# Optimization experiments

Hardware: AMD Instinct MI355X
Metric: run time of the kernel (lower is better)

Reference implementation:

```python
"""Hybrid diffusion / flow-matching backbone: 4 interleaved layers over latent tokens with a context prefix.

Layer i uses token mixer (i mod 2): 0 = Conformer convolution module, 1 = differential attention
(2-D axial rotary on latent tokens). Every layer is followed by a dense SwiGLU FFN. All sub-layers are
pre-RMSNorm + adaLN (shift, scale, gate) modulated: latent tokens by c, context tokens by c_ctx,
through the same per-layer linear map. Context tokens share all trunk weights, read only context tokens;
latent queries attend in one softmax to all latent keys plus all context keys.

Inputs:  x (BATCH, SEQ, D_MODEL), c (BATCH, D_MODEL), ctx (BATCH, CTX_LEN, D_MODEL), c_ctx (D_MODEL,),
         plus stacked per-layer parameters.
Output:  latent stream (BATCH, SEQ, D_MODEL) after the final RMSNorm.
"""
import math
import jax, jax.numpy as jnp
from jax import lax

D_MODEL = 1024
BATCH = 8
SEQ = 2048
DEPTH = 4

GRID_W = 64
CTX_LEN = 256
N_MIXERS = 2
N_CONV_LAYERS = (DEPTH + N_MIXERS - 1) // N_MIXERS
N_ATTN_LAYERS = DEPTH // N_MIXERS
CONV_WIDTH = 31
QK_HEAD_DIM = 64
V_HEAD_DIM = 2 * QK_HEAD_DIM
ATTN_HEADS = D_MODEL // V_HEAD_DIM
ROT_AXIS_DIM = QK_HEAD_DIM // 2
ROPE_BASE = 10000.0
Q_BLOCK = 128
FFN_HIDDEN = ((-(-8 * D_MODEL // 3) + 255) // 256) * 256
N_MOD = 6
EPS = 1e-6


def _rmsnorm(x, g):
    xf = x.astype(jnp.float32)
    y = xf * lax.rsqrt(jnp.mean(xf * xf, axis=-1, keepdims=True) + EPS)
    return (y * g.astype(jnp.float32)).astype(x.dtype)


def _layernorm(x, g, b):
    xf = x.astype(jnp.float32)
    mu = jnp.mean(xf, axis=-1, keepdims=True)
    var = jnp.mean(jnp.square(xf - mu), axis=-1, keepdims=True)
    y = (xf - mu) * lax.rsqrt(var + EPS)
    return (y * g.astype(jnp.float32) + b.astype(jnp.float32)).astype(x.dtype)


def _modulate(h, shift, scale):
    return h * (1 + scale) + shift


def _axial_rope_tables(rows, dtype):
    row = jnp.repeat(jnp.arange(rows, dtype=jnp.float32), GRID_W)
    col = jnp.tile(jnp.arange(GRID_W, dtype=jnp.float32), rows)
    inv = ROPE_BASE ** (-2.0 * jnp.arange(ROT_AXIS_DIM // 2, dtype=jnp.float32) / ROT_AXIS_DIM)
    ang_r = row[:, None] * inv[None, :]
    ang_c = col[:, None] * inv[None, :]
    ang = jnp.concatenate([ang_r, ang_r, ang_c, ang_c], axis=-1)
    return jnp.cos(ang).astype(dtype), jnp.sin(ang).astype(dtype)


def _apply_rope(x, cos, sin):
    xs = x.reshape(x.shape[:-1] + (2, 2, ROT_AXIS_DIM // 2))
    rot = jnp.stack([-xs[..., 1, :], xs[..., 0, :]], axis=-2).reshape(x.shape)
    c = cos[None, :, None, None, :]
    s = sin[None, :, None, None, :]
    return x * c + rot * s


def _conv_module(h, pw1_w, pw1_b, dw_w, dw_b, ln_g, ln_b, pw2_w, pw2_b):
    u = h @ pw1_w + pw1_b
    a, g = jnp.split(u, 2, axis=-1)
    u = a * jax.nn.sigmoid(g)
    u = lax.conv_general_dilated(
        u, dw_w[:, None, :].astype(u.dtype), window_strides=(1,),
        padding=[(CONV_WIDTH // 2, CONV_WIDTH // 2)],
        dimension_numbers=('NWC', 'WIO', 'NWC'),
        feature_group_count=D_MODEL) + dw_b
    u = jax.nn.silu(_layernorm(u, ln_g, ln_b))
    return u @ pw2_w + pw2_b


def _qkv(h, w_qkv):
    B, L, _ = h.shape
    q, k, v = jnp.split(h @ w_qkv, 3, axis=-1)
    q = q.reshape(B, L, ATTN_HEADS, 2, QK_HEAD_DIM)
    k = k.reshape(B, L, ATTN_HEADS, 2, QK_HEAD_DIM)
    v = v.reshape(B, L, ATTN_HEADS, V_HEAD_DIM)
    return q, k, v


def _diff_core(q, k, v, lam):
    s = jnp.einsum('bqhrd,bkhrd->bhrqk', q, k, preferred_element_type=jnp.float32)
    p = jax.nn.softmax(s * (1.0 / math.sqrt(QK_HEAD_DIM)), axis=-1)
    a = p[:, :, 0] - lam * p[:, :, 1]
    return jnp.einsum('bhqk,bkhe->bqhe', a.astype(v.dtype), v)


def _diff_attention(n_lat, n_ctx, w_qkv, lam_vec, subln_g, w_o, lam_init, cos, sin, with_ctx):
    B, L, _ = n_lat.shape
    q_l, k_l, v_l = _qkv(n_lat, w_qkv)
    q_c, k_c, v_c = _qkv(n_ctx, w_qkv)
    q_l = _apply_rope(q_l, cos, sin)
    k_l = _apply_rope(k_l, cos, sin)
    lv = lam_vec.astype(jnp.float32)
    lam = jnp.exp(jnp.dot(lv[0], lv[1])) - jnp.exp(jnp.dot(lv[2], lv[3])) + lam_init
    k_all = jnp.concatenate([k_c, k_l], axis=1)
    v_all = jnp.concatenate([v_c, v_l], axis=1)
    nb = L // Q_BLOCK
    qb = jnp.swapaxes(q_l.reshape(B, nb, Q_BLOCK, ATTN_HEADS, 2, QK_HEAD_DIM), 0, 1)
    ob = lax.map(lambda qblk: _diff_core(qblk, k_all, v_all, lam), qb)
    o_l = jnp.swapaxes(ob, 0, 1).reshape(B, L, ATTN_HEADS, V_HEAD_DIM)
    o_l = (_rmsnorm(o_l, subln_g) * (1.0 - lam_init)).reshape(B, L, D_MODEL) @ w_o
    if not with_ctx:
        return o_l, None
    o_c = _diff_core(q_c, k_c, v_c, lam)
    o_c = (_rmsnorm(o_c, subln_g) * (1.0 - lam_init)).reshape(B, n_ctx.shape[1], D_MODEL) @ w_o
    return o_l, o_c


def _swiglu(h, w_in, w_out):
    g, u = jnp.split(h @ w_in, 2, axis=-1)
    return (jax.nn.silu(g) * u) @ w_out


def setup_inputs(seed: int = 0) -> dict:
    key = jax.random.key(seed)
    ks = jax.random.split(key, 22)
    D = D_MODEL

    def nrm(k, shape, scale):
        return jax.random.normal(k, shape, jnp.float32) * scale

    return {
        'x': nrm(ks[0], (BATCH, SEQ, D), 1.0),
        'c': nrm(ks[1], (BATCH, D), 1.0),
        'ctx': nrm(ks[2], (BATCH, CTX_LEN, D), 1.0),
        'c_ctx': nrm(ks[3], (D,), 1.0),
        'mod_w': nrm(ks[4], (DEPTH, D, N_MOD * D), 0.5 * D ** -0.5),
        'mod_b': nrm(ks[5], (DEPTH, N_MOD * D), 0.02),
        'norm_g': 1.0 + nrm(ks[6], (DEPTH, 2, D), 0.02),
        'conv_pw1_w': nrm(ks[7], (N_CONV_LAYERS, D, 2 * D), D ** -0.5),
        'conv_pw1_b': nrm(ks[8], (N_CONV_LAYERS, 2 * D), 0.02),
        'conv_dw_w': nrm(ks[9], (N_CONV_LAYERS, CONV_WIDTH, D), CONV_WIDTH ** -0.5),
        'conv_dw_b': nrm(ks[10], (N_CONV_LAYERS, D), 0.02),
        'conv_ln_g': 1.0 + nrm(ks[11], (N_CONV_LAYERS, D), 0.02),
        'conv_ln_b': nrm(ks[12], (N_CONV_LAYERS, D), 0.02),
        'conv_pw2_w': nrm(ks[13], (N_CONV_LAYERS, D, D), D ** -0.5),
        'conv_pw2_b': nrm(ks[14], (N_CONV_LAYERS, D), 0.02),
        'attn_w_qkv': nrm(ks[15], (N_ATTN_LAYERS, D, 3 * D), D ** -0.5),
        'attn_lambda': nrm(ks[16], (N_ATTN_LAYERS, 4, QK_HEAD_DIM), 0.1),
        'attn_subln_g': 1.0 + nrm(ks[17], (N_ATTN_LAYERS, V_HEAD_DIM), 0.02),
        'attn_w_o': nrm(ks[18], (N_ATTN_LAYERS, D, D), D ** -0.5),
        'ffn_w_in': nrm(ks[19], (DEPTH, D, 2 * FFN_HIDDEN), D ** -0.5),
        'ffn_w_out': nrm(ks[20], (DEPTH, FFN_HIDDEN, D), FFN_HIDDEN ** -0.5),
        'final_g': 1.0 + nrm(ks[21], (D,), 0.02),
    }


def reference(x, c, ctx, c_ctx, mod_w, mod_b, norm_g,
              conv_pw1_w, conv_pw1_b, conv_dw_w, conv_dw_b, conv_ln_g, conv_ln_b, conv_pw2_w, conv_pw2_b,
              attn_w_qkv, attn_lambda, attn_subln_g, attn_w_o,
              ffn_w_in, ffn_w_out, final_g):
    L = x.shape[1]
    ROWS = L // GRID_W
    cos, sin = _axial_rope_tables(ROWS, x.dtype)
    s_lat = jax.nn.silu(c)
    s_ctx = jax.nn.silu(c_ctx)
    h_lat, h_ctx = x, ctx
    for i in range(DEPTH):
        with_ctx = i < DEPTH - 1
        m_l = jnp.split((s_lat @ mod_w[i] + mod_b[i])[:, None, :], N_MOD, axis=-1)
        m_c = jnp.split((s_ctx @ mod_w[i] + mod_b[i])[None, None, :], N_MOD, axis=-1)
        n_l = _modulate(_rmsnorm(h_lat, norm_g[i, 0]), m_l[0], m_l[1])
        n_c = _modulate(_rmsnorm(h_ctx, norm_g[i, 0]), m_c[0], m_c[1])
        j = i // N_MIXERS
        if i % N_MIXERS == 0:
            cp = (conv_pw1_w[j], conv_pw1_b[j], conv_dw_w[j], conv_dw_b[j],
                  conv_ln_g[j], conv_ln_b[j], conv_pw2_w[j], conv_pw2_b[j])
            y_l = _conv_module(n_l, *cp)
            y_c = _conv_module(n_c, *cp) if with_ctx else None
        else:
            lam_init = 0.8 - 0.6 * math.exp(-0.3 * i)
            y_l, y_c = _diff_attention(n_l, n_c, attn_w_qkv[j], attn_lambda[j], attn_subln_g[j],
                                       attn_w_o[j], lam_init, cos, sin, with_ctx)
        h_lat = h_lat + m_l[2] * y_l
        f_l = _modulate(_rmsnorm(h_lat, norm_g[i, 1]), m_l[3], m_l[4])
        h_lat = h_lat + m_l[5] * _swiglu(f_l, ffn_w_in[i], ffn_w_out[i])
        if with_ctx:
            h_ctx = h_ctx + m_c[2] * y_c
            f_c = _modulate(_rmsnorm(h_ctx, norm_g[i, 1]), m_c[3], m_c[4])
            h_ctx = h_ctx + m_c[5] * _swiglu(f_c, ffn_w_in[i], ffn_w_out[i])
    return _rmsnorm(h_lat, final_g)
```

## Files before the change

### kernel.hip

```cpp
#include <hip/hip_runtime.h>
#include <hip/hip_cooperative_groups.h>
#include <cstdio>
namespace cg = cooperative_groups;

#ifndef DUP_FLAG
#define DUP_FLAG 0
#endif
#ifndef MULTI_LAUNCH
#define MULTI_LAUNCH 0
#endif

typedef unsigned short u16;
using bf16x8 = __attribute__((ext_vector_type(8))) short;
using f32x4 = __attribute__((ext_vector_type(4))) float;
using u32x4 = __attribute__((ext_vector_type(4))) unsigned;

constexpr int D = 1024, NB = 8, SEQ = 2048, CTX = 256, DEPTH = 4;
constexpr int TL = NB * SEQ;
constexpr int TCX = NB * CTX;
constexpr int T = TL + TCX;
constexpr int FH = 2816;
constexpr int KEYS = CTX + SEQ;
constexpr int NPH = 2 + 7 * DEPTH;
constexpr float EPS = 1e-6f;

constexpr size_t al256(size_t x) { return (x + 255) & ~(size_t)255; }
constexpr size_t OFF_WPW1 = 0;
constexpr size_t OFF_WPW2 = OFF_WPW1 + al256((size_t)2 * 2048 * 1024 * 2);
constexpr size_t OFF_WQKV = OFF_WPW2 + al256((size_t)2 * 1024 * 1024 * 2);
constexpr size_t OFF_WO = OFF_WQKV + al256((size_t)2 * 3072 * 1024 * 2);
constexpr size_t OFF_WFIN = OFF_WO + al256((size_t)2 * 1024 * 1024 * 2);
constexpr size_t OFF_WFOUT = OFF_WFIN + al256((size_t)4 * 5632 * 1024 * 2);
constexpr size_t OFF_H = OFF_WFOUT + al256((size_t)4 * 1024 * FH * 2);
constexpr size_t OFF_NBUF = OFF_H + al256((size_t)T * 1024 * 4);
constexpr size_t OFF_BIG = OFF_NBUF + al256((size_t)T * 1024 * 2);
constexpr size_t OFF_VBUF = OFF_BIG + al256((size_t)T * 3072 * 2);
constexpr size_t OFF_MODV = OFF_VBUF + al256((size_t)T * 1024 * 2);
constexpr size_t OFF_ROPE = OFF_MODV + al256((size_t)4 * 9 * 6144 * 4);
constexpr size_t WS_NEED = OFF_ROPE + al256((size_t)1024 * 8);

struct Params {
  const float* in[22];
  float* outp;
  char* ws;
  __device__ __forceinline__ const float* x() const { return in[0]; }
  __device__ __forceinline__ const float* c() const { return in[1]; }
  __device__ __forceinline__ const float* ctx() const { return in[2]; }
  __device__ __forceinline__ const float* c_ctx() const { return in[3]; }
  __device__ __forceinline__ const float* mod_w() const { return in[4]; }
  __device__ __forceinline__ const float* mod_b() const { return in[5]; }
  __device__ __forceinline__ const float* norm_g() const { return in[6]; }
  __device__ __forceinline__ const float* pw1_w() const { return in[7]; }
  __device__ __forceinline__ const float* pw1_b() const { return in[8]; }
  __device__ __forceinline__ const float* dw_w() const { return in[9]; }
  __device__ __forceinline__ const float* dw_b() const { return in[10]; }
  __device__ __forceinline__ const float* ln_g() const { return in[11]; }
  __device__ __forceinline__ const float* ln_b() const { return in[12]; }
  __device__ __forceinline__ const float* pw2_w() const { return in[13]; }
  __device__ __forceinline__ const float* pw2_b() const { return in[14]; }
  __device__ __forceinline__ const float* wqkv() const { return in[15]; }
  __device__ __forceinline__ const float* lam() const { return in[16]; }
  __device__ __forceinline__ const float* subln() const { return in[17]; }
  __device__ __forceinline__ const float* wo() const { return in[18]; }
  __device__ __forceinline__ const float* ffn_in() const { return in[19]; }
  __device__ __forceinline__ const float* ffn_out() const { return in[20]; }
  __device__ __forceinline__ const float* final_g() const { return in[21]; }
  __device__ __forceinline__ float* out() const { return outp; }
  __device__ __forceinline__ u16* w_pw1() const { return (u16*)(ws + OFF_WPW1); }
  __device__ __forceinline__ u16* w_pw2() const { return (u16*)(ws + OFF_WPW2); }
  __device__ __forceinline__ u16* w_qkv() const { return (u16*)(ws + OFF_WQKV); }
  __device__ __forceinline__ u16* w_o() const { return (u16*)(ws + OFF_WO); }
  __device__ __forceinline__ u16* w_fin() const { return (u16*)(ws + OFF_WFIN); }
  __device__ __forceinline__ u16* w_fout() const { return (u16*)(ws + OFF_WFOUT); }
  __device__ __forceinline__ float* h() const { return (float*)(ws + OFF_H); }
  __device__ __forceinline__ u16* nbuf() const { return (u16*)(ws + OFF_NBUF); }
  __device__ __forceinline__ u16* big() const { return (u16*)(ws + OFF_BIG); }
  __device__ __forceinline__ u16* vbuf() const { return (u16*)(ws + OFF_VBUF); }
  __device__ __forceinline__ float* modv() const { return (float*)(ws + OFF_MODV); }
  __device__ __forceinline__ float2* rope() const { return (float2*)(ws + OFF_ROPE); }
};

typedef __bf16 bf2v __attribute__((ext_vector_type(2)));
typedef float f2v __attribute__((ext_vector_type(2)));
__device__ __forceinline__ unsigned pack2(float a, float b) {
  f2v v = {a, b};
  bf2v r = __builtin_convertvector(v, bf2v);
  return *(unsigned*)&r;
}
__device__ __forceinline__ u16 f2bf(float f) { return (u16)(pack2(f, 0.f) & 0xffffu); }
__device__ __forceinline__ float bf2f(unsigned v) { return __uint_as_float(v << 16); }
__device__ __forceinline__ int tile_off(int row, int chunk) { return row * 128 + (((chunk ^ row) & 7) << 4); }
__device__ __forceinline__ float fexp2(float x) { return __builtin_amdgcn_exp2f(x); }
__device__ __forceinline__ float sigmoidf_(float x) { return __builtin_amdgcn_rcpf(1.f + __expf(-x)); }

__device__ __forceinline__ int otid() { int t = threadIdx.x; asm volatile("" : "+v"(t)); return t; }

struct WDesc { const float* sp; u16* dp; int N, K; };
__device__ __forceinline__ WDesc wconv_decode(const Params& p, int item, int tid) {
  int K, N, half = 0, tpl, ntN, base;
  const float* src; u16* dst;
  if (item < 1024)      { base = 0;    K = 1024; N = 2048; half = 1024; tpl = 512;  ntN = 32; src = p.pw1_w();  dst = p.w_pw1(); }
  else if (item < 1536) { base = 1024; K = 1024; N = 1024;              tpl = 256;  ntN = 16; src = p.pw2_w();  dst = p.w_pw2(); }
  else if (item < 3072) { base = 1536; K = 1024; N = 3072;              tpl = 768;  ntN = 48; src = p.wqkv();   dst = p.w_qkv(); }
  else if (item < 3584) { base = 3072; K = 1024; N = 1024;              tpl = 256;  ntN = 16; src = p.wo();     dst = p.w_o(); }
  else if (item < 9216) { base = 3584; K = 1024; N = 5632; half = 2816; tpl = 1408; ntN = 88; src = p.ffn_in(); dst = p.w_fin(); }
  else                  { base = 9216; K = 2816; N = 1024;              tpl = 704;  ntN = 16; src = p.ffn_out(); dst = p.w_fout(); }
  const int it = item - base;
  const int l = it / tpl, rem = it % tpl, kt = rem / ntN, nt = rem % ntN;
  src += (size_t)l * K * N; dst += (size_t)l * K * N;
  const int nl = tid & 63, kk0 = tid >> 6;
  const int np = nt * 64 + nl;
  int sc = np;
  if (half) { int blk = np >> 5, w = np & 31; sc = blk * 16 + (w & 15) + ((w >> 4) ? half : 0); }
  WDesc d;
  d.sp = src + (size_t)(kt * 64 + kk0) * N + sc;
  d.dp = dst + (size_t)(nt * 64 + (tid >> 2)) * K + kt * 64 + (tid & 3) * 16;
  d.N = N; d.K = K;
  return d;
}

__device__ void wconv_loop(const Params& p, char* smem) {
  float* tl = (float*)smem;
  const int tid = otid();
  const int nl = tid & 63, kk0 = tid >> 6, nl2 = tid >> 2, kq = tid & 3;
  int item = blockIdx.x;
  if (item >= 12032) return;
  float v[16];
  WDesc d = wconv_decode(p, item, tid);
#pragma unroll
  for (int i = 0; i < 16; ++i) v[i] = d.sp[(size_t)(4 * i) * d.N];
  for (; item < 12032; item += gridDim.x) {
#pragma unroll
    for (int i = 0; i < 16; ++i) tl[(kk0 + 4 * i) * 65 + nl] = v[i];
    u16* dp = d.dp;
    const int nxt = item + gridDim.x;
    if (nxt < 12032) {
      d = wconv_decode(p, nxt, tid);
#pragma unroll
      for (int i = 0; i < 16; ++i) v[i] = d.sp[(size_t)(4 * i) * d.N];
    }
    __syncthreads();
    unsigned pk[8];
#pragma unroll
    for (int e = 0; e < 8; ++e) pk[e] = pack2(tl[(kq * 16 + 2 * e) * 65 + nl2], tl[(kq * 16 + 2 * e + 1) * 65 + nl2]);
    ((uint4*)dp)[0] = make_uint4(pk[0], pk[1], pk[2], pk[3]);
    ((uint4*)dp)[1] = make_uint4(pk[4], pk[5], pk[6], pk[7]);
    __syncthreads();
  }
}

__device__ void prologue_phase(const Params& p, char* smem) {
  const int tid = otid(), wid = tid >> 6, lane = tid & 63;
  if (blockIdx.x < 384) {
    float* s = (float*)smem;
    float* red = (float*)(smem + 36864);
    for (int idx = tid; idx < 9 * 1024; idx += 256) {
      int r = idx >> 10, k = idx & 1023;
      float cv = r < 8 ? p.c()[r * 1024 + k] : p.c_ctx()[k];
      s[idx] = cv * sigmoidf_(cv);
    }
    __syncthreads();
    for (int item = blockIdx.x; item < 384; item += gridDim.x) {
      int i = item / 96, cgp = item % 96;
      float a[9];
#pragma unroll
      for (int r = 0; r < 9; ++r) a[r] = 0.f;
      const float* wp = p.mod_w() + ((size_t)i * 1024 + wid * 256) * 6144 + cgp * 64 + lane;
#pragma unroll 4
      for (int k4 = 0; k4 < 256; k4 += 4) {
        float w0 = wp[(size_t)(k4 + 0) * 6144], w1 = wp[(size_t)(k4 + 1) * 6144];
        float w2 = wp[(size_t)(k4 + 2) * 6144], w3 = wp[(size_t)(k4 + 3) * 6144];
#pragma unroll
        for (int r = 0; r < 9; ++r) {
          float4 sv = *(const float4*)&s[r * 1024 + wid * 256 + k4];
          a[r] += sv.x * w0 + sv.y * w1 + sv.z * w2 + sv.w * w3;
        }
      }
#pragma unroll
      for (int r = 0; r < 9; ++r) red[(wid * 9 + r) * 64 + lane] = a[r];
      __syncthreads();
      for (int idx = tid; idx < 9 * 64; idx += 256) {
        int r = idx >> 6, l = idx & 63;
        float v = red[(0 * 9 + r) * 64 + l] + red[(1 * 9 + r) * 64 + l] + red[(2 * 9 + r) * 64 + l] + red[(3 * 9 + r) * 64 + l];
        v += p.mod_b()[i * 6144 + cgp * 64 + l];
        p.modv()[((size_t)i * 9 + r) * 6144 + cgp * 64 + l] = v;
      }
      __syncthreads();
    }
  }
  if (blockIdx.x == gridDim.x - 1) {
    for (int idx = tid; idx < 1024; idx += 256) {
      int pos = idx >> 4, f = idx & 15;
      float inv = powf(10000.f, -(float)f / 16.f);
      float ang = (float)pos * inv;
      p.rope()[idx] = make_float2(cosf(ang), sinf(ang));
    }
  }
  wconv_loop(p, smem);
  {
    const float4* x4 = (const float4*)p.x(); const float4* c4 = (const float4*)p.ctx(); float4* h4 = (float4*)p.h();
    for (int idx = blockIdx.x * 256 + tid; idx < T * 256; idx += gridDim.x * 256)
      h4[idx] = idx < TL * 256 ? x4[idx] : c4[idx - TL * 256];
  }
}

__device__ void norm_phase(const Params& p, int layer, int which, int M) {
  const int tid = otid(), wid = tid >> 6, lane = tid & 63;
  const float* g = p.norm_g() + (layer * 2 + which) * 1024;
  const int stride = gridDim.x * 4;
  for (int row = blockIdx.x * 4 + wid; row < M; row += 2 * stride) {
    const int rowB = row + stride;
    const bool hasB = rowB < M;
    const int rB = hasB ? rowB : row;
    const float4* hpA = (const float4*)(p.h() + (size_t)row * 1024);
    const float4* hpB = (const float4*)(p.h() + (size_t)rB * 1024);
    float4 va[4], vb[4];
#pragma unroll
    for (int i = 0; i < 4; ++i) { va[i] = hpA[lane + 64 * i]; vb[i] = hpB[lane + 64 * i]; }
    float sa = 0.f, sb = 0.f;
#pragma unroll
    for (int i = 0; i < 4; ++i) {
      sa += va[i].x * va[i].x + va[i].y * va[i].y + va[i].z * va[i].z + va[i].w * va[i].w;
      sb += vb[i].x * vb[i].x + vb[i].y * vb[i].y + vb[i].z * vb[i].z + vb[i].w * vb[i].w;
    }
#pragma unroll
    for (int o = 32; o >= 1; o >>= 1) { sa += __shfl_xor(sa, o); sb += __shfl_xor(sb, o); }
    const float rstdA = rsqrtf(sa * (1.f / 1024.f) + EPS), rstdB = rsqrtf(sb * (1.f / 1024.f) + EPS);
    const int ra = row < TL ? row / SEQ : 8, rb = rB < TL ? rB / SEQ : 8;
    const float* mva = p.modv() + ((size_t)layer * 9 + ra) * 6144;
    const float* mvb = p.modv() + ((size_t)layer * 9 + rb) * 6144;
    const int so = (which ? 3 : 0) * 1024, co = (which ? 4 : 1) * 1024;
    uint2* opA = (uint2*)(p.nbuf() + (size_t)row * 1024);
    uint2* opB = (uint2*)(p.nbuf() + (size_t)rB * 1024);
#pragma unroll
    for (int i = 0; i < 4; ++i) {
      const int c4 = lane + 64 * i;
      const float4 gg = ((const float4*)g)[c4];
      {
        const float4 s4 = ((const float4*)(mva + co))[c4], h4 = ((const float4*)(mva + so))[c4];
        float y0 = va[i].x * rstdA * gg.x * (1.f + s4.x) + h4.x, y1 = va[i].y * rstdA * gg.y * (1.f + s4.y) + h4.y;
        float y2 = va[i].z * rstdA * gg.z * (1.f + s4.z) + h4.z, y3 = va[i].w * rstdA * gg.w * (1.f + s4.w) + h4.w;
        opA[c4] = make_uint2(pack2(y0, y1), pack2(y2, y3));
      }
      if (hasB) {
        const float4 s4 = ((const float4*)(mvb + co))[c4], h4 = ((const float4*)(mvb + so))[c4];
        float y0 = vb[i].x * rstdB * gg.x * (1.f + s4.x) + h4.x, y1 = vb[i].y * rstdB * gg.y * (1.f + s4.y) + h4.y;
        float y2 = vb[i].z * rstdB * gg.z * (1.f + s4.z) + h4.z, y3 = vb[i].w * rstdB * gg.w * (1.f + s4.w) + h4.w;
        opB[c4] = make_uint2(pack2(y0, y1), pack2(y2, y3));
      }
    }
  }
}

__device__ void final_phase(const Params& p) {
  const int tid = otid(), wid = tid >> 6, lane = tid & 63;
  for (int row = blockIdx.x * 4 + wid; row < TL; row += gridDim.x * 4) {
    const float4* hp = (const float4*)(p.h() + (size_t)row * 1024);
    float4 v[4];
    float ss = 0.f;
#pragma unroll
    for (int i = 0; i < 4; ++i) { v[i] = hp[lane + 64 * i]; ss += v[i].x * v[i].x + v[i].y * v[i].y + v[i].z * v[i].z + v[i].w * v[i].w; }
#pragma unroll
    for (int o = 32; o >= 1; o >>= 1) ss += __shfl_xor(ss, o);
    float rstd = rsqrtf(ss * (1.f / 1024.f) + EPS);
    float4* op = (float4*)(p.out() + (size_t)row * 1024);
#pragma unroll
    for (int i = 0; i < 4; ++i) {
      int c4 = lane + 64 * i;
      float4 gg = ((const float4*)p.final_g())[c4];
      float4 ov = make_float4(v[i].x * rstd * gg.x, v[i].y * rstd * gg.y, v[i].z * rstd * gg.z, v[i].w * rstd * gg.w);
      op[c4] = ov;
    }
  }
}

template <int K, int EPI>
__device__ __forceinline__ void gemm_run(const Params& p, const u16* __restrict__ A, const u16* __restrict__ Bt,
                          int Mt, int Nt, int layer, int gidx, const float* __restrict__ bias, char* smem) {
  const int tid = otid(), wid = tid >> 6, lane = tid & 63, wr = wid >> 1, wc = wid & 1, fr = lane & 15, fq = lane >> 4;
  const int xcd = blockIdx.x & 7, rank = blockIdx.x >> 3, rpx = gridDim.x >> 3;
  const int SN = (Nt & 7) == 0 ? 8 : 4, SM = 64 / SN;
  const int nsn = Nt / SN, total_s = (Mt / SM) * nsn;
  const int cq = rank < 64 ? (64 - rank + rpx - 1) / rpx : 0;
  const int nsx = xcd < total_s ? (total_s - xcd + 7) / 8 : 0;
  const int ntile = cq * nsx;
  if (ntile == 0) return;
#define TILE_MN(i_, mt_, nt_)                                              \
  {                                                                        \
    const int si_ = (i_) / cq, qi_ = (i_) - si_ * cq;                      \
    const int sidx_ = xcd + 8 * si_, q_ = rank + rpx * qi_;                \
    const int ms_ = sidx_ / nsn, ns_ = sidx_ - ms_ * nsn;                  \
    mt_ = ms_ * SM + q_ / SN;                                              \
    nt_ = ns_ * SN + q_ % SN;                                              \
  }
  constexpr int nk = K / 64;
  const int lrow = tid >> 3, lc = tid & 7;
  const int toff = lrow * K + lc * 8;
  const int loff = tile_off(lrow, lc);
  const int aoff = tile_off(wr * 64 + fr, fq);
  const int boff = tile_off(wc * 64 + fr, fq);
  u32x4 ra0_0, ra1_0, ra2_0, ra3_0, rb0_0, rb1_0, rb2_0, rb3_0;
  u32x4 ra0_1, ra1_1, ra2_1, ra3_1, rb0_1, rb1_1, rb2_1, rb3_1;
#define GLD(dst, ptr) dst = *(const u32x4*)(ptr)
#define G_LOAD(S, ko)                          \
  GLD(ra0_##S, pa + 0 * 32 * K + (ko));        \
  GLD(ra1_##S, pa + 1 * 32 * K + (ko));        \
  GLD(ra2_##S, pa + 2 * 32 * K + (ko));        \
  GLD(ra3_##S, pa + 3 * 32 * K + (ko));        \
  GLD(rb0_##S, pb + 0 * 32 * K + (ko));        \
  GLD(rb1_##S, pb + 1 * 32 * K + (ko));        \
  GLD(rb2_##S, pb + 2 * 32 * K + (ko));        \
  GLD(rb3_##S, pb + 3 * 32 * K + (ko));
#define VMWAIT(N, S)
#define L_STORE(S, base)                                                \
  *(u32x4*)((base) + loff + 0 * 4096) = ra0_##S;                          \
  *(u32x4*)((base) + loff + 1 * 4096) = ra1_##S;                          \
  *(u32x4*)((base) + loff + 2 * 4096) = ra2_##S;                          \
  *(u32x4*)((base) + loff + 3 * 4096) = ra3_##S;                          \
  *(u32x4*)((base) + 16384 + loff + 0 * 4096) = rb0_##S;                  \
  *(u32x4*)((base) + 16384 + loff + 1 * 4096) = rb1_##S;                  \
  *(u32x4*)((base) + 16384 + loff + 2 * 4096) = rb2_##S;                  \
  *(u32x4*)((base) + 16384 + loff + 3 * 4096) = rb3_##S;
#define MMA_TILE(As_, Bs_)                                                                        \
  __builtin_amdgcn_s_setprio(1);                                                                  \
  _Pragma("unroll") for (int ks = 0; ks < 2; ++ks) {                                              \
    bf16x8 af[4], bfr[4];                                                                         \
    _Pragma("unroll") for (int mi = 0; mi < 4; ++mi) af[mi] = *(const bf16x8*)((As_) + (aoff ^ (ks << 6)) + mi * 2048);  \
    _Pragma("unroll") for (int ni = 0; ni < 4; ++ni) bfr[ni] = *(const bf16x8*)((Bs_) + (boff ^ (ks << 6)) + ni * 2048); \
    _Pragma("unroll") for (int mi = 0; mi < 4; ++mi)                                              \
      _Pragma("unroll") for (int ni = 0; ni < 4; ++ni)                                            \
        acc[mi][ni] = __builtin_amdgcn_mfma_f32_16x16x32_bf16(af[mi], bfr[ni], acc[mi][ni], 0, 0, 0); \
  }                                                                                               \
  __builtin_amdgcn_s_setprio(0);
  int mt, nt;
  TILE_MN(0, mt, nt)
  const u16* pa = A + (size_t)mt * 128 * K + toff;
  const u16* pb = Bt + (size_t)nt * 128 * K + toff;
  G_LOAD(0, 0)
#pragma unroll 1
  for (int ti = 0; ti < ntile; ++ti) {
  const int brow = mt * 128, bcol = nt * 128;
  f32x4 acc[4][4];
#pragma unroll
  for (int i = 0; i < 4; ++i)
#pragma unroll
    for (int j = 0; j < 4; ++j) acc[i][j] = f32x4{0.f, 0.f, 0.f, 0.f};
  L_STORE(0, smem)
  if constexpr (EPI != 1) {
  G_LOAD(1, 64)
  __syncthreads();
#pragma unroll
  for (int kt = 0; kt < nk; kt += 2) {
    if (kt + 2 < nk) { G_LOAD(0, (kt + 2) * 64) }
    __builtin_amdgcn_sched_barrier(0);
    MMA_TILE(smem, smem + 16384)
    __builtin_amdgcn_sched_barrier(0);
    L_STORE(1, smem + 32768)
    __syncthreads();
    if (kt + 3 < nk) { G_LOAD(1, (kt + 3) * 64) }
    __builtin_amdgcn_sched_barrier(0);
    MMA_TILE(smem + 32768, smem + 32768 + 16384)
    __builtin_amdgcn_sched_barrier(0);
    if (kt + 2 < nk) { L_STORE(0, smem) }
    __syncthreads();
  }
  } else {
  __syncthreads();
#pragma unroll 1
  for (int kt = 0; kt < nk; ++kt) {
    const int cur = kt & 1;
    if (kt + 1 < nk) { G_LOAD(0, (kt + 1) * 64) }
    __builtin_amdgcn_sched_barrier(0);
    MMA_TILE(smem + cur * 32768, smem + cur * 32768 + 16384)
    __builtin_amdgcn_sched_barrier(0);
    if (kt + 1 < nk) { L_STORE(0, smem + (cur ^ 1) * 32768) }
    __syncthreads();
  }
  }
  int mt2 = mt, nt2 = nt;
  if (ti + 1 < ntile) {
    TILE_MN(ti + 1, mt2, nt2)
    pa = A + (size_t)mt2 * 128 * K + toff;
    pb = Bt + (size_t)nt2 * 128 * K + toff;
    if constexpr (EPI != 1) { G_LOAD(0, 0) }
  }
  __builtin_amdgcn_sched_barrier(0);
  const int r0 = brow + wr * 64;
  char* stg = smem + wid * 16384;
  if constexpr (EPI == 0 || EPI == 3) {
    const int OW = (EPI == 0) ? 1024 : FH;
    u16* outp = p.big();
    const int jch0 = (bcol + wc * 64) >> 1;
#pragma unroll
    for (int pp = 0; pp < 2; ++pp) {
      float b0 = 0.f, b1 = 0.f;
      if (bias) { b0 = bias[jch0 + pp * 16 + fr]; b1 = bias[1024 + jch0 + pp * 16 + fr]; }
#pragma unroll
      for (int mi = 0; mi < 4; ++mi)
#pragma unroll
        for (int j = 0; j < 4; ++j) {
          float a = acc[mi][2 * pp][j] + b0, g = acc[mi][2 * pp + 1][j] + b1;
          float sg = sigmoidf_(EPI == 0 ? g : a);
          float v = (EPI == 0) ? a * sg : a * sg * g;
          *(u16*)(stg + (mi * 16 + fq * 4 + j) * 80 + (pp * 16 + fr) * 2) = f2bf(v);
        }
    }
    __syncthreads();
#pragma unroll
    for (int it = 0; it < 4; ++it) {
      const int row = it * 16 + (lane >> 2), ch = lane & 3;
      u32x4 val = *(const u32x4*)(stg + row * 80 + ch * 16);
      *(u32x4*)(outp + (size_t)(r0 + row) * OW + jch0 + ch * 8) = val;
    }
    __syncthreads();
  } else if constexpr (EPI == 2) {
    float* sf = (float*)stg;
#pragma unroll
    for (int mi = 0; mi < 4; ++mi)
#pragma unroll
      for (int ni = 0; ni < 4; ++ni)
#pragma unroll
        for (int j = 0; j < 4; ++j) sf[(mi * 16 + fq * 4 + j) * 64 + ((ni ^ fq) << 4) + fr] = acc[mi][ni][j];
    __syncthreads();
    {
      const int r = brow < TL ? brow / SEQ : 8;
      const int c = lane & 15, rsub = lane >> 4;
      const int col0 = bcol + wc * 64 + c * 4;
      const float4 g4 = *(const float4*)(p.modv() + ((size_t)layer * 9 + r) * 6144 + gidx * 1024 + col0);
      float4 b4 = make_float4(0.f, 0.f, 0.f, 0.f);
      if (bias) b4 = *(const float4*)(bias + col0);
      float* hrow = p.h() + (size_t)(r0 + rsub) * 1024 + col0;
      const float* srow = sf + rsub * 64 + (c & 3) * 4;
#pragma unroll 1
      for (int it4 = 0; it4 < 4; ++it4) {
#pragma unroll
        for (int u = 0; u < 4; ++u) {
          const int grp = (c >> 2) ^ u;
          const float4 a4 = *(const float4*)(srow + u * 256 + grp * 16);
          float4* hp = (float4*)(hrow + u * 4096);
          float4 hv = *hp;
          hv.x += g4.x * (a4.x + b4.x); hv.y += g4.y * (a4.y + b4.y); hv.z += g4.z * (a4.z + b4.z); hv.w += g4.w * (a4.w + b4.w);
          *hp = hv;
        }
        hrow += 16 * 1024;
        srow += 16 * 64;
      }
    }
    __syncthreads();
  } else {
    const int region = nt >> 3, hd = nt & 7;
    const bool lat = brow < TL;
    const int b = lat ? brow / SEQ : (brow - TL) / CTX;
    const int kb = lat ? 256 + (r0 - b * SEQ) : (r0 - TL - b * CTX);
    const size_t bh = (size_t)(b * 8 + hd);
    u16* qb = p.big(); u16* kbuf = p.big() + (size_t)T * 1024; u16* vt = p.big() + (size_t)T * 2048;
    if (region < 2) {
      u16* dst = (region == 0 ? qb : kbuf) + ((bh * 2 + wc) * KEYS + kb) * 64;
      const float qs = region == 0 ? 0.125f * 1.44269504088896f : 1.f;
#pragma unroll
      for (int mi = 0; mi < 4; ++mi)
#pragma unroll
        for (int j = 0; j < 4; ++j) {
          int rl = mi * 16 + fq * 4 + j;
          float x0 = acc[mi][0][j], x1 = acc[mi][1][j], x2 = acc[mi][2][j], x3 = acc[mi][3][j];
          if (lat) {
            int t = kb - 256 + rl;
            float2 cr = p.rope()[(t >> 6) * 16 + fr], cc = p.rope()[(t & 63) * 16 + fr];
            float y0 = x0 * cr.x - x1 * cr.y, y1 = x1 * cr.x + x0 * cr.y;
            float y2 = x2 * cc.x - x3 * cc.y, y3 = x3 * cc.x + x2 * cc.y;
            x0 = y0; x1 = y1; x2 = y2; x3 = y3;
          }
          char* sp = stg + rl * 144 + fr * 2;
          *(u16*)(sp) = f2bf(x0 * qs); *(u16*)(sp + 32) = f2bf(x1 * qs); *(u16*)(sp + 64) = f2bf(x2 * qs); *(u16*)(sp + 96) = f2bf(x3 * qs);
          if (j == 3) asm volatile("" ::: "memory");
        }
      __syncthreads();
#pragma unroll
      for (int it = 0; it < 8; ++it) {
        const int row = it * 8 + (lane >> 3), ch = lane & 7;
        u32x4 val = *(const u32x4*)(stg + row * 144 + ch * 16);
        *(u32x4*)(dst + (size_t)row * 64 + ch * 8) = val;
      }
      __syncthreads();
    } else {
#pragma unroll
      for (int ni = 0; ni < 4; ++ni) {
        const int e = ni * 16 + fr;
#pragma unroll
        for (int mi = 0; mi < 4; ++mi) {
          int slot = (mi >> 1) * 32 + fq * 8 + (mi & 1) * 4;
          *(uint2*)(stg + e * 144 + slot * 2) = make_uint2(pack2(acc[mi][ni][0], acc[mi][ni][1]), pack2(acc[mi][ni][2], acc[mi][ni][3]));
        }
      }
      __syncthreads();
      u16* dp = vt + (bh * 128 + wc * 64) * KEYS + kb;
#pragma unroll
      for (int it = 0; it < 8; ++it) {
        const int row = it * 8 + (lane >> 3), ch = lane & 7;
        u32x4 val = *(const u32x4*)(stg + row * 144 + ch * 16);
        *(u32x4*)(dp + (size_t)row * KEYS + ch * 8) = val;
      }
      __syncthreads();
    }
  }
  if constexpr (EPI == 1) { if (ti + 1 < ntile) { G_LOAD(0, 0) } }
  mt = mt2; nt = nt2;
  }
#undef GLD
#undef VMWAIT
#undef G_LOAD
#undef L_STORE
#undef MMA_TILE
#undef TILE_MN
}

__device__ void gemm_phase(const Params& p, const u16* A, const u16* Bt, int K, int Mt, int Nt, int epi, int layer, int gidx,
                           const float* bias, char* smem) {
  if (K != 1024) gemm_run<FH, 2>(p, A, Bt, Mt, Nt, layer, gidx, bias, smem);
  else if (epi == 0) gemm_run<1024, 0>(p, A, Bt, Mt, Nt, layer, gidx, bias, smem);
  else if (epi == 1) gemm_run<1024, 1>(p, A, Bt, Mt, Nt, layer, gidx, bias, smem);
  else if (epi == 2) gemm_run<1024, 2>(p, A, Bt, Mt, Nt, layer, gidx, bias, smem);
  else gemm_run<1024, 3>(p, A, Bt, Mt, Nt, layer, gidx, bias, smem);
}

__device__ void conv_phase(const Params& p, int j, int M, char* smem) {
  const int tid = otid(), wid = tid >> 6, lane = tid & 63;
  float* cbuf = (float*)smem;
  const u16* U = p.big();
  for (int item = blockIdx.x; item < M / 8; item += gridDim.x) {
    const int t0 = item * 8;
    int s0, s1;
    if (t0 < TL) { s0 = (t0 / SEQ) * SEQ; s1 = s0 + SEQ; } else { s0 = TL + ((t0 - TL) / CTX) * CTX; s1 = s0 + CTX; }
#pragma unroll 1
    for (int g = 0; g < 2; ++g) {
      const int c = g * 512 + tid * 2;
      float acc[8][2];
      float w[31][2];
#pragma unroll
      for (int k = 0; k < 31; ++k) { float2 wv = *(const float2*)(p.dw_w() + ((size_t)j * 31 + k) * 1024 + c); w[k][0] = wv.x; w[k][1] = wv.y; }
      float2 bv = *(const float2*)(p.dw_b() + j * 1024 + c);
#pragma unroll
      for (int o = 0; o < 8; ++o) { acc[o][0] = bv.x; acc[o][1] = bv.y; }
#pragma unroll
      for (int ti = 0; ti < 38; ++ti) {
        int tin = t0 - 15 + ti;
        bool valid = tin >= s0 && tin < s1;
        int tc = min(max(tin, s0), s1 - 1);
        unsigned raw = *(const unsigned*)(U + (size_t)tc * 1024 + c);
        if (!valid) raw = 0u;
        float x0 = bf2f(raw & 0xffffu), x1 = bf2f(raw >> 16);
#pragma unroll
        for (int o = 0; o < 8; ++o) {
          const int k = ti - o;
          if (k >= 0 && k < 31) { acc[o][0] += x0 * w[k][0]; acc[o][1] += x1 * w[k][1]; }
        }
      }
#pragma unroll
      for (int o = 0; o < 8; ++o) *(float2*)(cbuf + o * 1024 + c) = make_float2(acc[o][0], acc[o][1]);
    }
    __syncthreads();
#pragma unroll
    for (int tt = 0; tt < 2; ++tt) {
      const int o = wid * 2 + tt;
      float4 v[4];
      float sm = 0.f;
#pragma unroll
      for (int i = 0; i < 4; ++i) { v[i] = *(const float4*)(cbuf + o * 1024 + (lane + 64 * i) * 4); sm += v[i].x + v[i].y + v[i].z + v[i].w; }
#pragma unroll
      for (int sh = 32; sh >= 1; sh >>= 1) sm += __shfl_xor(sm, sh);
      const float mean = sm * (1.f / 1024.f);
      float sq = 0.f;
#pragma unroll
      for (int i = 0; i < 4; ++i) {
        v[i].x -= mean; v[i].y -= mean; v[i].z -= mean; v[i].w -= mean;
        sq += v[i].x * v[i].x + v[i].y * v[i].y + v[i].z * v[i].z + v[i].w * v[i].w;
      }
#pragma unroll
      for (int sh = 32; sh >= 1; sh >>= 1) sq += __shfl_xor(sq, sh);
      const float rstd = rsqrtf(sq * (1.f / 1024.f) + EPS);
      uint2* op = (uint2*)(p.vbuf() + (size_t)(t0 + o) * 1024);
#pragma unroll
      for (int i = 0; i < 4; ++i) {
        int c4 = lane + 64 * i;
        float4 lg = ((const float4*)(p.ln_g() + j * 1024))[c4], lb = ((const float4*)(p.ln_b() + j * 1024))[c4];
        float y0 = v[i].x * rstd * lg.x + lb.x, y1 = v[i].y * rstd * lg.y + lb.y;
        float y2 = v[i].z * rstd * lg.z + lb.z, y3 = v[i].w * rstd * lg.w + lb.w;
        y0 *= sigmoidf_(y0); y1 *= sigmoidf_(y1); y2 *= sigmoidf_(y2); y3 *= sigmoidf_(y3);
        op[c4] = make_uint2(pack2(y0, y1), pack2(y2, y3));
      }
    }
    __syncthreads();
  }
}

__device__ void attn_item(const Params& p, int b, int hd, int q0, int nkeys, int out_row0, float lam, float oscale,
                          const float* __restrict__ subg, char* smem) {
  const int tid = otid(), wid = tid >> 6, lane = tid & 63, fr = lane & 15, fq = lane >> 4;
  const int comp = wid & 1, qg = wid >> 1;
  const size_t bh = (size_t)(b * 8 + hd);
  const u16* qb = p.big(); const u16* kbuf = p.big() + (size_t)T * 1024; const u16* vtb = p.big() + (size_t)T * 2048;
  const u16* Qp = qb + ((bh * 2 + comp) * KEYS + q0 + qg * 32) * 64;
  bf16x8 qf[2][2];
#pragma unroll
  for (int qs = 0; qs < 2; ++qs)
#pragma unroll
    for (int ks = 0; ks < 2; ++ks) qf[qs][ks] = *(const bf16x8*)(Qp + (qs * 16 + fr) * 64 + ks * 32 + fq * 8);
  const u16* K1p = kbuf + (bh * 2 + 0) * KEYS * 64;
  const u16* K2p = kbuf + (bh * 2 + 1) * KEYS * 64;
  const u16* Vp = vtb + bh * 128 * KEYS;
  const int lrow = tid >> 3, lc = tid & 7;
  u32x4 rg0, rg1, rg2, rg3, rg4, rg5, rg6, rg7;
#define ATT_GLOAD(kt_)                                                                         \
  {                                                                                            \
    const int key0 = (kt_) * 64;                                                               \
    rg0 = *(const u32x4*)(K1p + (size_t)(key0 + lrow) * 64 + lc * 8);                          \
    rg1 = *(const u32x4*)(K1p + (size_t)(key0 + lrow + 32) * 64 + lc * 8);                     \
    rg2 = *(const u32x4*)(K2p + (size_t)(key0 + lrow) * 64 + lc * 8);                          \
    rg3 = *(const u32x4*)(K2p + (size_t)(key0 + lrow + 32) * 64 + lc * 8);                     \
    rg4 = *(const u32x4*)(Vp + (size_t)(lrow) * KEYS + key0 + lc * 8);                         \
    rg5 = *(const u32x4*)(Vp + (size_t)(lrow + 32) * KEYS + key0 + lc * 8);                    \
    rg6 = *(const u32x4*)(Vp + (size_t)(lrow + 64) * KEYS + key0 + lc * 8);                    \
    rg7 = *(const u32x4*)(Vp + (size_t)(lrow + 96) * KEYS + key0 + lc * 8);                    \
  }
#define ATT_LSTORE(buf_)                                                                       \
  {                                                                                            \
    char* bs_ = smem + (buf_) * 32768 + tile_off(lrow, lc);                                    \
    *(u32x4*)(bs_) = rg0;                                                                      \
    *(u32x4*)(bs_ + 4096) = rg1;                                                               \
    *(u32x4*)(bs_ + 8192) = rg2;                                                               \
    *(u32x4*)(bs_ + 8192 + 4096) = rg3;                                                        \
    *(u32x4*)(bs_ + 16384) = rg4;                                                              \
    *(u32x4*)(bs_ + 16384 + 4096) = rg5;                                                       \
    *(u32x4*)(bs_ + 16384 + 8192) = rg6;                                                       \
    *(u32x4*)(bs_ + 16384 + 12288) = rg7;                                                      \
  }
  f32x4 O[8][2];
#pragma unroll
  for (int e = 0; e < 8; ++e) { O[e][0] = f32x4{0.f, 0.f, 0.f, 0.f}; O[e][1] = f32x4{0.f, 0.f, 0.f, 0.f}; }
  float m[2] = {-1e30f, -1e30f}, l[2] = {0.f, 0.f};
  const int ntile = nkeys >> 6;
  ATT_GLOAD(0);
  ATT_LSTORE(0);
  __syncthreads();
  for (int kt = 0; kt < ntile; ++kt) {
    const int cur = kt & 1;
    if (kt + 1 < ntile) ATT_GLOAD(kt + 1);
    const char* base = smem + cur * 32768;
    const char* Kc = base + comp * 8192;
    const char* Vt = base + 16384;
    f32x4 S[4][2];
#pragma unroll
    for (int i = 0; i < 4; ++i) { S[i][0] = f32x4{0.f, 0.f, 0.f, 0.f}; S[i][1] = f32x4{0.f, 0.f, 0.f, 0.f}; }
    __builtin_amdgcn_s_setprio(1);
#pragma unroll
    for (int ks = 0; ks < 2; ++ks)
#pragma unroll
      for (int ksub = 0; ksub < 4; ++ksub) {
        bf16x8 kf = *(const bf16x8*)(Kc + tile_off(ksub * 16 + fr, ks * 4 + fq));
#pragma unroll
        for (int qs = 0; qs < 2; ++qs) S[ksub][qs] = __builtin_amdgcn_mfma_f32_16x16x32_bf16(kf, qf[qs][ks], S[ksub][qs], 0, 0, 0);
      }
    __builtin_amdgcn_s_setprio(0);
#pragma unroll
    for (int qs = 0; qs < 2; ++qs) {
      float mx = -1e30f;
#pragma unroll
      for (int ksub = 0; ksub < 4; ++ksub)
#pragma unroll
        for (int j = 0; j < 4; ++j) mx = fmaxf(mx, S[ksub][qs][j]);
      mx = fmaxf(mx, __shfl_xor(mx, 16));
      mx = fmaxf(mx, __shfl_xor(mx, 32));
      float mn = fmaxf(m[qs], mx);
      float alpha = fexp2(m[qs] - mn);
      m[qs] = mn;
      float rs = 0.f;
#pragma unroll
      for (int ksub = 0; ksub < 4; ++ksub)
#pragma unroll
        for (int j = 0; j < 4; ++j) { float pv = fexp2(S[ksub][qs][j] - mn); S[ksub][qs][j] = pv; rs += pv; }
      l[qs] = l[qs] * alpha + rs;
      if (__builtin_amdgcn_ballot_w64(alpha != 1.f) != 0) {
#pragma unroll
        for (int e = 0; e < 8; ++e) O[e][qs] *= alpha;
      }
    }
    bf16x8 pf[2][2];
#pragma unroll
    for (int qs = 0; qs < 2; ++qs)
#pragma unroll
      for (int s = 0; s < 2; ++s) {
        unsigned u0 = pack2(S[2 * s][qs][0], S[2 * s][qs][1]), u1 = pack2(S[2 * s][qs][2], S[2 * s][qs][3]);
        unsigned u2 = pack2(S[2 * s + 1][qs][0], S[2 * s + 1][qs][1]), u3 = pack2(S[2 * s + 1][qs][2], S[2 * s + 1][qs][3]);
        uint4 uu = make_uint4(u0, u1, u2, u3);
        pf[qs][s] = *(bf16x8*)&uu;
      }
    __builtin_amdgcn_s_setprio(1);
#pragma unroll
    for (int s = 0; s < 2; ++s)
#pragma unroll
      for (int e = 0; e < 8; ++e) {
        bf16x8 vf = *(const bf16x8*)(Vt + tile_off(e * 16 + fr, s * 4 + fq));
#pragma unroll
        for (int qs = 0; qs < 2; ++qs) O[e][qs] = __builtin_amdgcn_mfma_f32_16x16x32_bf16(vf, pf[qs][s], O[e][qs], 0, 0, 0);
      }
    __builtin_amdgcn_s_setprio(0);
    if (kt + 1 < ntile) ATT_LSTORE(cur ^ 1);
    __syncthreads();
  }
#undef ATT_GLOAD
#undef ATT_LSTORE
#pragma unroll
  for (int qs = 0; qs < 2; ++qs) {
    float ls = l[qs];
    ls += __shfl_xor(ls, 16);
    ls += __shfl_xor(ls, 32);
    float inv = (comp ? lam : 1.f) / ls;
#pragma unroll
    for (int e = 0; e < 8; ++e) O[e][qs] *= inv;
  }
  float* ex = (float*)smem;
  if (comp == 1) {
#pragma unroll
    for (int e = 0; e < 8; ++e)
#pragma unroll
      for (int qs = 0; qs < 2; ++qs) *(f32x4*)(ex + ((((qg * 8 + e) * 2 + qs) * 64 + lane) << 2)) = O[e][qs];
  }
  __syncthreads();
  if (comp == 0) {
#pragma unroll
    for (int qs = 0; qs < 2; ++qs) {
      float ssq = 0.f;
#pragma unroll
      for (int e = 0; e < 8; ++e) {
        f32x4 o2 = *(const f32x4*)(ex + ((((qg * 8 + e) * 2 + qs) * 64 + lane) << 2));
        O[e][qs] -= o2;
#pragma unroll
        for (int j = 0; j < 4; ++j) ssq += O[e][qs][j] * O[e][qs][j];
      }
      ssq += __shfl_xor(ssq, 16);
      ssq += __shfl_xor(ssq, 32);
      float rstd = rsqrtf(ssq * (1.f / 128.f) + EPS) * oscale;
      u16* op = p.vbuf() + (size_t)(out_row0 + qg * 32 + qs * 16 + fr) * 1024 + hd * 128 + fq * 4;
#pragma unroll
      for (int e = 0; e < 8; ++e) {
        float4 sg = *(const float4*)(subg + e * 16 + fq * 4);
        *(uint2*)(op + e * 16) = make_uint2(pack2(O[e][qs][0] * rstd * sg.x, O[e][qs][1] * rstd * sg.y),
                                            pack2(O[e][qs][2] * rstd * sg.z, O[e][qs][3] * rstd * sg.w));
      }
    }
  }
  __syncthreads();
}

__device__ void attn_phase(const Params& p, int layer, bool with_ctx, char* smem) {
  const int ja = layer >> 1;
  const float* lv = p.lam() + ja * 256;
  float d01 = 0.f, d23 = 0.f;
  for (int i = 0; i < 64; ++i) { d01 += lv[i] * lv[64 + i]; d23 += lv[128 + i] * lv[192 + i]; }
  const float lam_init = 0.8f - 0.6f * expf(-0.3f * (float)layer);
  const float lam = expf(d01) - expf(d23) + lam_init;
  const float* subg = p.subln() + ja * 128;
  {
    const int xcd = blockIdx.x & 7, rank = blockIdx.x >> 3, rpx = gridDim.x >> 3;
    for (int r = 0; r < 4; ++r)
      for (int q = rank; q < 64; q += rpx) {
        const int bh = r * 16 + xcd * 2 + (q >> 5), qt = q & 31;
        const int b = bh >> 3, hd = bh & 7;
        attn_item(p, b, hd, 256 + qt * 64, KEYS, b * SEQ + qt * 64, lam, 1.f - lam_init, subg, smem);
      }
  }
  if (with_ctx) {
    for (int it = blockIdx.x; it < 256; it += gridDim.x) {
      const int qt = it & 3, hd = (it >> 2) & 7, b = it >> 5;
      attn_item(p, b, hd, qt * 64, CTX, TL + b * CTX + qt * 64, lam, 1.f - lam_init, subg, smem);
    }
  }
}

__device__ void run_phase(const Params& p, int ph_in, char* smem) {
  const int ph = ph_in & 0xffff; const bool noepi = (ph_in >> 16) != 0;
  if (ph == 0) { prologue_phase(p, smem); return; }
  if (ph == NPH - 1) { final_phase(p); return; }
  const int layer = (ph - 1) / 7, sub = (ph - 1) % 7;
  const bool last = layer == DEPTH - 1;
  const int M = last ? TL : T;
  const bool is_conv = (layer & 1) == 0;
  const int j = layer >> 1;
  if (sub == 0 || sub == 4) { norm_phase(p, layer, sub == 4 ? 1 : 0, sub == 0 ? T : M); return; }
  if (sub == 2) {
    if (is_conv) conv_phase(p, j, T, smem);
    else attn_phase(p, layer, !last, smem);
    return;
  }
  const u16 *A, *Bt; int K = 1024, Nt, epi, gidx = 0, mtiles = M / 128; const float* bias = nullptr;
  if (sub == 1) {
    A = p.nbuf(); mtiles = T / 128;
    if (is_conv) { Bt = p.w_pw1() + (size_t)j * 2048 * 1024; Nt = 16; epi = 0; bias = p.pw1_b() + j * 2048; }
    else { Bt = p.w_qkv() + (size_t)j * 3072 * 1024; Nt = 24; epi = 1; }
  } else if (sub == 3) {
    A = p.vbuf(); Nt = 8; epi = 2; gidx = 2;
    if (is_conv) { Bt = p.w_pw2() + (size_t)j * 1024 * 1024; bias = p.pw2_b() + j * 1024; }
    else Bt = p.w_o() + (size_t)j * 1024 * 1024;
  } else if (sub == 5) {
    A = p.nbuf(); Bt = p.w_fin() + (size_t)layer * 5632 * 1024; Nt = 44; epi = 3;
  } else {
    A = p.big(); Bt = p.w_fout() + (size_t)layer * 1024 * FH; K = FH; Nt = 8; epi = 2; gidx = 5;
  }
  gemm_phase(p, A, Bt, K, mtiles, Nt, epi, layer, gidx, bias, smem);
}

__device__ __forceinline__ unsigned xcc_id() { return (unsigned)__builtin_amdgcn_s_getreg((3 << 11) | 20) & 0xFu; }
__device__ __forceinline__ void grid_barrier(unsigned* bar, unsigned xcc, unsigned k, unsigned nloc, unsigned nx) {
  __syncthreads();
  if (threadIdx.x == 0) {
    unsigned a = __hip_atomic_fetch_add(&bar[1024 + xcc * 64], 1u, __ATOMIC_RELAXED, __HIP_MEMORY_SCOPE_AGENT) + 1u;
    if (a == k * nloc) {
      __builtin_amdgcn_fence(__ATOMIC_RELEASE, "agent");
      asm volatile("s_waitcnt vmcnt(0)" ::: "memory");
      __hip_atomic_fetch_add(&bar[2048], 1u, __ATOMIC_RELAXED, __HIP_MEMORY_SCOPE_AGENT);
    }
    while (__hip_atomic_load(&bar[2048], __ATOMIC_RELAXED, __HIP_MEMORY_SCOPE_AGENT) < k * nx) __builtin_amdgcn_s_sleep(2);
    __builtin_amdgcn_fence(__ATOMIC_ACQUIRE, "agent");
    asm volatile("s_waitcnt vmcnt(0)" ::: "memory");
  }
  __syncthreads();
}

__global__ void __launch_bounds__(256, 2) mega(Params p, int ph_begin, int ph_end, int use_sync) {
  __shared__ __attribute__((aligned(16))) char smem[65536];
  __shared__ unsigned s_cnt[2];
  cg::grid_group grid = cg::this_grid();
  unsigned* bar = (unsigned*)(p.ws + WS_NEED);
  const unsigned xcc = xcc_id();
  if (use_sync && threadIdx.x == 0) __hip_atomic_fetch_add(&bar[xcc * 64], 1u, __ATOMIC_RELAXED, __HIP_MEMORY_SCOPE_AGENT);
  unsigned k = 0, nloc = 1, nx = 1;
  for (int ph = ph_begin; ph < ph_end; ++ph) {
    run_phase(p, ph, smem);
#ifdef DUP_MASK
    if (ph > ph_begin) {
      const int sub = (ph >= 1 && ph < NPH - 1) ? (ph - 1) % 7 : -1, layer = (ph - 1) / 7;
      bool dup = false;
      if ((DUP_MASK & 1) && sub == 2 && (layer & 1)) dup = true;
      if ((DUP_MASK & 2) && (sub == 1 || sub == 5)) dup = true;
      if ((DUP_MASK & 4) && sub == 2 && !(layer & 1)) dup = true;
      if ((DUP_MASK & 8) && (sub == 0 || sub == 4)) dup = true;
      if (dup) { ++k; grid_barrier(bar, xcc, k, nloc, nx); run_phase(p, ph | DUP_FLAG, smem); }
    }
#endif
    if (use_sync && ph + 1 < ph_end) {
      if (ph == ph_begin) {
        grid.sync();
        if (threadIdx.x == 0) {
          unsigned cnt = 0;
          for (int j = 0; j < 16; ++j) cnt += __hip_atomic_load(&bar[j * 64], __ATOMIC_RELAXED, __HIP_MEMORY_SCOPE_AGENT) ? 1u : 0u;
          s_cnt[0] = __hip_atomic_load(&bar[xcc * 64], __ATOMIC_RELAXED, __HIP_MEMORY_SCOPE_AGENT);
          s_cnt[1] = cnt;
        }
        __syncthreads();
        nloc = __builtin_amdgcn_readfirstlane(s_cnt[0]); nx = __builtin_amdgcn_readfirstlane(s_cnt[1]);
      } else {
        ++k;
        grid_barrier(bar, xcc, k, nloc, nx);
      }
    }
  }
}

extern "C" void kernel_launch(void* const* d_in, const int* in_sizes, int n_in, void* d_out, int out_size, void* d_ws,
                              size_t ws_size, hipStream_t stream) {
  Params p{};
  for (int i = 0; i < 22; ++i) p.in[i] = (const float*)d_in[i];
  p.outp = (float*)d_out;
  p.ws = (char*)d_ws;
  if (WS_NEED + 16384 > ws_size || n_in < 22) return;
  static int grid_blocks = 0;
  if (!grid_blocks) {
    int dev = 0, cus = 0, per_cu = 0;
    hipGetDevice(&dev);
    hipDeviceGetAttribute(&cus, hipDeviceAttributeMultiprocessorCount, dev);
    hipOccupancyMaxActiveBlocksPerMultiprocessor(&per_cu, mega, 256, 0);
    if (per_cu > 2) per_cu = 2;
    if (per_cu < 1) per_cu = 1;
    grid_blocks = cus * per_cu;
  }
#if MULTI_LAUNCH
  for (int ph = 0; ph < NPH; ++ph) mega<<<grid_blocks, 256, 0, stream>>>(p, ph, ph + 1, 0);
#else
  hipMemsetAsync((char*)d_ws + WS_NEED, 0, 16384, stream);
  int b = 0, e = NPH, s = 1;
  void* args[] = {&p, &b, &e, &s};
  hipError_t err = hipLaunchCooperativeKernel((void*)mega, dim3(grid_blocks), dim3(256), args, 0, stream);
  if (err != hipSuccess) fprintf(stderr, "cooperative launch failed: %s (grid %d)\n", hipGetErrorString(err), grid_blocks);
#endif
}
```

Measured before the change: 4.221 ms.

## Stream GEMM K-tiles into LDS with global_load_lds direct DMA

Replaces the register-staged global-to-LDS pipeline in the persistent GEMM main loop with global_load_lds_dwordx4 instructions that write straight into shared memory. The swizzled layout is rebuilt through a per-lane XOR offset. This removes the VGPR staging buffers and the ds_write traffic, which should lower register pressure. In exchange, each iteration now waits on vmcnt(0) before the barrier, so load latency is overlapped across only one MMA tile instead of the previous two-stage register prefetch.

Result: faster. 3.902 ms (-7.5%).

```diff
diff --git a/kernel.hip b/kernel.hip
--- a/kernel.hip
+++ b/kernel.hip
@@ -300,7 +300,6 @@
   const int aoff = tile_off(wr * 64 + fr, fq);
   const int boff = tile_off(wc * 64 + fr, fq);
   u32x4 ra0_0, ra1_0, ra2_0, ra3_0, rb0_0, rb1_0, rb2_0, rb3_0;
-  u32x4 ra0_1, ra1_1, ra2_1, ra3_1, rb0_1, rb1_1, rb2_1, rb3_1;
 #define GLD(dst, ptr) dst = *(const u32x4*)(ptr)
 #define G_LOAD(S, ko)                          \
   GLD(ra0_##S, pa + 0 * 32 * K + (ko));        \
@@ -321,6 +320,16 @@
   *(u32x4*)((base) + 16384 + loff + 1 * 4096) = rb1_##S;                  \
   *(u32x4*)((base) + 16384 + loff + 2 * 4096) = rb2_##S;                  \
   *(u32x4*)((base) + 16384 + loff + 3 * 4096) = rb3_##S;
+#define DMA1(sbase, m0v) asm volatile("s_mov_b32 m0, %2\n\ts_nop 0\n\tglobal_load_lds_dwordx4 %0, %1" ::"v"(dvoff), "s"(sbase), "s"(m0v) : "memory", "m0")
+#define DMA_LOAD(sb, ko)                                   \
+  DMA1(Au + 0 * 32 * K + (ko), (sb) + 0 * 4096);           \
+  DMA1(Au + 1 * 32 * K + (ko), (sb) + 1 * 4096);           \
+  DMA1(Au + 2 * 32 * K + (ko), (sb) + 2 * 4096);           \
+  DMA1(Au + 3 * 32 * K + (ko), (sb) + 3 * 4096);           \
+  DMA1(Bu + 0 * 32 * K + (ko), (sb) + 16384 + 0 * 4096);   \
+  DMA1(Bu + 1 * 32 * K + (ko), (sb) + 16384 + 1 * 4096);   \
+  DMA1(Bu + 2 * 32 * K + (ko), (sb) + 16384 + 2 * 4096);   \
+  DMA1(Bu + 3 * 32 * K + (ko), (sb) + 16384 + 3 * 4096);
 #define MMA_TILE(As_, Bs_)                                                                        \
   __builtin_amdgcn_s_setprio(1);                                                                  \
   _Pragma("unroll") for (int ks = 0; ks < 2; ++ks) {                                              \
@@ -346,36 +355,25 @@
 #pragma unroll
     for (int j = 0; j < 4; ++j) acc[i][j] = f32x4{0.f, 0.f, 0.f, 0.f};
   L_STORE(0, smem)
-  if constexpr (EPI != 1) {
-  G_LOAD(1, 64)
   __syncthreads();
-#pragma unroll
-  for (int kt = 0; kt < nk; kt += 2) {
-    if (kt + 2 < nk) { G_LOAD(0, (kt + 2) * 64) }
-    __builtin_amdgcn_sched_barrier(0);
-    MMA_TILE(smem, smem + 16384)
-    __builtin_amdgcn_sched_barrier(0);
-    L_STORE(1, smem + 32768)
-    __syncthreads();
-    if (kt + 3 < nk) { G_LOAD(1, (kt + 3) * 64) }
-    __builtin_amdgcn_sched_barrier(0);
-    MMA_TILE(smem + 32768, smem + 32768 + 16384)
-    __builtin_amdgcn_sched_barrier(0);
-    if (kt + 2 < nk) { L_STORE(0, smem) }
-    __syncthreads();
-  }
-  } else {
-  __syncthreads();
-#pragma unroll 1
-  for (int kt = 0; kt < nk; ++kt) {
-    const int cur = kt & 1;
-    if (kt + 1 < nk) { G_LOAD(0, (kt + 1) * 64) }
-    __builtin_amdgcn_sched_barrier(0);
-    MMA_TILE(smem + cur * 32768, smem + cur * 32768 + 16384)
-    __builtin_amdgcn_sched_barrier(0);
-    if (kt + 1 < nk) { L_STORE(0, smem + (cur ^ 1) * 32768) }
-    __syncthreads();
-  }
+  {
+    const unsigned dvoff = (unsigned)(lrow * K + ((lc ^ lrow) & 7) * 8) * 2u;
+    const u16* Au = A + (size_t)mt * 128 * K;
+    const u16* Bu = Bt + (size_t)nt * 128 * K;
+    const unsigned sm0 = __builtin_amdgcn_readfirstlane((unsigned)(size_t)smem) + __builtin_amdgcn_readfirstlane(wid) * 1024u;
+#pragma unroll 2
+    for (int kt = 0; kt < nk; ++kt) {
+      const int cur = kt & 1;
+      if (kt + 1 < nk) {
+        const unsigned sb = sm0 + (unsigned)(cur ^ 1) * 32768u;
+        DMA_LOAD(sb, (kt + 1) * 64)
+      }
+      __builtin_amdgcn_sched_barrier(0);
+      MMA_TILE(smem + cur * 32768, smem + cur * 32768 + 16384)
+      __builtin_amdgcn_sched_barrier(0);
+      asm volatile("s_waitcnt vmcnt(0)" ::: "memory");
+      __syncthreads();
+    }
   }
   int mt2 = mt, nt2 = nt;
   if (ti + 1 < ntile) {
@@ -511,6 +509,8 @@
 #undef G_LOAD
 #undef L_STORE
 #undef MMA_TILE
+#undef DMA1
+#undef DMA_LOAD
 #undef TILE_MN
 }
 
```
